# Kernel tuning notes

Measured on AMD Instinct MI355X. Metric: run time of the kernel, lower is better.

Reference implementation:

```python
"""Two layers of a hybrid decoder trunk with Griffin-style gated parallel token mixers.

Each layer:
  h   = RMSNorm(x)
  z   = h @ W_in   (single combined projection; columns split among the HGRN2 head group,
                    the sliding-window attention head group and the two branch gates)
  y_A = HGRN2 gated linear recurrence with state expansion (chunkwise), per-head RMSNorm,
        swish output gate, projected to D_MODEL
  y_B = causal sliding-window (128) GQA with QK-norm, ALiBi and learned per-head sinks,
        banded blocks, projected to D_MODEL
  x   = x + W_o (sigmoid(g_A) * y_A + sigmoid(g_B) * y_B)
  x   = x + W_down relu(W_up RMSNorm(x))^2
Input x: (BATCH, SEQ, D_MODEL) float32.  Output: (BATCH, SEQ, D_MODEL).
"""
import jax, jax.numpy as jnp
from jax import lax
import numpy as np

D_MODEL = 2048
BATCH = 2
SEQ = 16384
DEPTH = 2

HG_HEADS = 8
HG_KDIM = 128
HG_VDIM = 128
HG_QF = HG_HEADS * HG_KDIM
HG_WIDTH = HG_HEADS * HG_VDIM
HG_CHUNK = 64
AT_HEADS = 16
AT_KV_HEADS = 2
AT_HEAD_DIM = 64
AT_GROUP = AT_HEADS // AT_KV_HEADS
AT_WIDTH = AT_HEADS * AT_HEAD_DIM
AT_KV_WIDTH = AT_KV_HEADS * AT_HEAD_DIM
WINDOW = 128
BLOCK = 128
D_FF = 4 * D_MODEL
EPS = 1e-6

SPLIT_SIZES = (HG_QF, HG_QF, HG_WIDTH, HG_WIDTH, AT_WIDTH, AT_KV_WIDTH, AT_KV_WIDTH, D_MODEL, D_MODEL)
D_IN = sum(SPLIT_SIZES)


def rmsnorm(x, g):
    xf = x.astype(jnp.float32)
    y = xf * lax.rsqrt(jnp.mean(xf * xf, axis=-1, keepdims=True) + EPS)
    return (y * g.astype(jnp.float32)).astype(x.dtype)


def alibi_slopes(n):
    return jnp.asarray(2.0 ** (-8.0 * (np.arange(n, dtype=np.float32) + 1.0) / n), dtype=jnp.float32)


def hgrn2(q, f_logit, i, lb):
    """q, f_logit: (B,T,H*K); i: (B,T,H*V); lb: (H*K,) lower bound. Returns (B,T,H,V) float32."""
    bsz, t_len, _ = q.shape
    n_chunks = t_len // HG_CHUNK
    c = HG_CHUNK
    lb = lb.astype(jnp.float32)
    qf = jax.nn.silu(q.astype(jnp.float32))
    fg = lb + (1.0 - lb) * jax.nn.sigmoid(f_logit.astype(jnp.float32))
    kf = 1.0 - fg
    logf = jnp.log(fg)

    def chunks(a, d):
        return a.reshape(bsz, n_chunks, c, HG_HEADS, d).transpose(0, 1, 3, 2, 4)

    q_c = chunks(qf, HG_KDIM)
    k_c = chunks(kf, HG_KDIM)
    g_c = chunks(logf, HG_KDIM)
    v_c = chunks(i.astype(jnp.float32), HG_VDIM)
    cum = jnp.cumsum(g_c, axis=3)
    ref = cum[:, :, :, c // 2 - 1:c // 2]
    a = jnp.einsum('bnhck,bnhsk->bnhcs', q_c * jnp.exp(cum - ref), k_c * jnp.exp(ref - cum))
    causal = jnp.tril(jnp.ones((c, c), dtype=bool))
    a = jnp.where(causal, a, 0.0)
    o_intra = jnp.einsum('bnhcs,bnhsv->bnhcv', a, v_c)
    last = cum[:, :, :, -1:]
    q_out = q_c * jnp.exp(cum)
    k_state = k_c * jnp.exp(last - cum)
    decay_last = jnp.exp(last[:, :, :, 0, :])

    def step(state, xs):
        qo, ks, vs, dl = xs
        o = jnp.einsum('bhck,bhkv->bhcv', qo, state)
        state = dl[..., None] * state + jnp.einsum('bhck,bhcv->bhkv', ks, vs)
        return state, o

    xs = (jnp.moveaxis(q_out, 1, 0), jnp.moveaxis(k_state, 1, 0),
          jnp.moveaxis(v_c, 1, 0), jnp.moveaxis(decay_last, 1, 0))
    s0 = jnp.zeros((bsz, HG_HEADS, HG_KDIM, HG_VDIM), jnp.float32)
    _, o_inter = lax.scan(step, s0, xs)
    o = o_intra + jnp.moveaxis(o_inter, 0, 1)
    return o.transpose(0, 1, 3, 2, 4).reshape(bsz, t_len, HG_HEADS, HG_VDIM)


def swa_sinks(q, k, v, sinks):
    """q: (B,T,Hq,D); k, v: (B,T,Hkv,D); sinks: (Hq,). Causal window WINDOW, banded blocks."""
    bsz, t_len = q.shape[0], q.shape[1]
    nb = t_len // BLOCK
    qb = q.reshape(bsz, nb, BLOCK, AT_KV_HEADS, AT_GROUP, AT_HEAD_DIM)
    pad = jnp.zeros((bsz, BLOCK, AT_KV_HEADS, AT_HEAD_DIM), k.dtype)

    def band(a):
        ap = jnp.concatenate([pad, a], axis=1).reshape(bsz, nb + 1, BLOCK, AT_KV_HEADS, AT_HEAD_DIM)
        return jnp.concatenate([ap[:, :-1], ap[:, 1:]], axis=2)

    kb = band(k)
    vb = band(v)
    scale = AT_HEAD_DIM ** -0.5
    s = jnp.einsum('bnqhgd,bnkhd->bnhgqk', qb, kb).astype(jnp.float32) * scale
    qi = jnp.arange(BLOCK)[:, None]
    kj = jnp.arange(2 * BLOCK)[None, :]
    dist = qi + BLOCK - kj
    in_band = (dist >= 0) & (dist < WINDOW)
    blk = jnp.arange(nb)[:, None, None]
    valid = in_band[None] & ((blk > 0) | (kj[None] >= BLOCK))
    slopes = alibi_slopes(AT_HEADS)
    bias = -slopes[:, None, None] * dist.astype(jnp.float32)[None]
    s = s + bias.reshape(AT_KV_HEADS, AT_GROUP, BLOCK, 2 * BLOCK)[None, None]
    s = jnp.where(valid[None, :, None, None], s, -jnp.inf)
    sink = sinks.astype(jnp.float32).reshape(AT_KV_HEADS, AT_GROUP)[None, None, :, :, None, None]
    m = jnp.maximum(jnp.max(s, axis=-1, keepdims=True), sink)
    p = jnp.exp(s - m)
    p = p / (jnp.sum(p, axis=-1, keepdims=True) + jnp.exp(sink - m))
    o = jnp.einsum('bnhgqk,bnkhd->bnqhgd', p.astype(v.dtype), vb)
    return o.reshape(bsz, t_len, AT_WIDTH)


def setup_inputs(seed: int = 0) -> dict:
    key = jax.random.key(seed)
    ks = jax.random.split(key, 14)
    f32 = jnp.float32
    L = DEPTH
    return {
        "x": jax.random.normal(ks[0], (BATCH, SEQ, D_MODEL), f32),
        "norm_mix": 1.0 + 0.1 * jax.random.normal(ks[1], (L, D_MODEL), f32),
        "w_in": jax.random.normal(ks[2], (L, D_MODEL, D_IN), f32) * D_MODEL ** -0.5,
        "lb_logits": 0.5 * jax.random.normal(ks[3], (L, HG_QF), f32),
        "hg_norm": 1.0 + 0.1 * jax.random.normal(ks[4], (L, HG_VDIM), f32),
        "q_norm": 1.0 + 0.1 * jax.random.normal(ks[5], (L, AT_HEAD_DIM), f32),
        "k_norm": 1.0 + 0.1 * jax.random.normal(ks[6], (L, AT_HEAD_DIM), f32),
        "sinks": 0.5 * jax.random.normal(ks[7], (L, AT_HEADS), f32),
        "w_hg_out": jax.random.normal(ks[8], (L, HG_WIDTH, D_MODEL), f32) * HG_WIDTH ** -0.5,
        "w_at_out": jax.random.normal(ks[9], (L, AT_WIDTH, D_MODEL), f32) * AT_WIDTH ** -0.5,
        "w_out": jax.random.normal(ks[10], (L, D_MODEL, D_MODEL), f32) * D_MODEL ** -0.5,
        "norm_ffn": 1.0 + 0.1 * jax.random.normal(ks[11], (L, D_MODEL), f32),
        "w_up": jax.random.normal(ks[12], (L, D_MODEL, D_FF), f32) * D_MODEL ** -0.5,
        "w_down": jax.random.normal(ks[13], (L, D_FF, D_MODEL), f32) * (0.5 * D_FF ** -0.5),
    }


def reference(x, norm_mix, w_in, lb_logits, hg_norm, q_norm, k_norm, sinks,
              w_hg_out, w_at_out, w_out, norm_ffn, w_up, w_down):
    bsz, t_len, _ = x.shape
    lbp = jax.nn.softmax(lb_logits.astype(jnp.float32), axis=0)
    lower_bounds = jnp.cumsum(lbp, axis=0) - lbp[0:1]
    offsets = [int(v) for v in np.cumsum(SPLIT_SIZES)[:-1]]
    for l in range(DEPTH):
        h = rmsnorm(x, norm_mix[l])
        z = h @ w_in[l]
        hq, hf, hi, hgate, aq, ak, av, g_hg, g_at = jnp.split(z, offsets, axis=-1)
        o_hg = hgrn2(hq, hf, hi, lower_bounds[l]).astype(x.dtype)
        o_hg = rmsnorm(o_hg, hg_norm[l]) * jax.nn.silu(hgate.reshape(bsz, t_len, HG_HEADS, HG_VDIM))
        y_hg = o_hg.reshape(bsz, t_len, HG_WIDTH) @ w_hg_out[l]
        qa = rmsnorm(aq.reshape(bsz, t_len, AT_HEADS, AT_HEAD_DIM), q_norm[l])
        ka = rmsnorm(ak.reshape(bsz, t_len, AT_KV_HEADS, AT_HEAD_DIM), k_norm[l])
        va = av.reshape(bsz, t_len, AT_KV_HEADS, AT_HEAD_DIM)
        y_at = swa_sinks(qa, ka, va, sinks[l]) @ w_at_out[l]
        mixed = jax.nn.sigmoid(g_hg) * y_hg + jax.nn.sigmoid(g_at) * y_at
        x = x + mixed @ w_out[l]
        h2 = rmsnorm(x, norm_ffn[l])
        x = x + jnp.square(jax.nn.relu(h2 @ w_up[l])) @ w_down[l]
    return x
```

## Files before the change

kernel.hip:

```cpp
#include <hip/hip_runtime.h>
#include <hip/hip_cooperative_groups.h>
#include <cstdio>
#include <cstdint>
namespace cg = cooperative_groups;
namespace pg8 {
#define PG8_LAS __attribute__((address_space(3)))
typedef unsigned short bf16_t;
typedef short bf16x8 __attribute__((ext_vector_type(8)));
typedef float f32x4 __attribute__((ext_vector_type(4)));
typedef unsigned u32x4 __attribute__((ext_vector_type(4)));
constexpr int BM = 256, BK = 64, HALF = 128, HTB = HALF * BK * 2  , STAGE_BYTES = 8 * HTB, NXCD = 8, WGM = 8;

__host__ __device__ __forceinline__ int lds_byte(int r, int c) { const int st = (r >> 4) * 2 + (c >> 5), rr = r & 15, cc = c & 31, ob = rr * 64 + cc * 2; return st * 1024 + (ob ^ (((ob >> 9) & 1) << 5)); }
__host__ __device__ __forceinline__ void stage_rc(int b, int& R, int& C) { const int st = b / 1024, sb = b % 1024, swz = sb ^ (((sb >> 9) & 1) << 5); R = (st >> 1) * 16 + swz / 64; C = (st & 1) * 32 + (swz % 64) / 2; }
__host__ __device__ __forceinline__ int perm32(int rho) { const int n = rho >> 4, i = rho & 15; return 8 * (i >> 2) + 4 * n + (i & 3); }

struct Unit { int pm, pn; };
struct Gemm { const bf16_t* A; const bf16_t* Bt; int M, N, K; };

struct StaticOrder {
    int nM, nN, nwg, G, c;
    __host__ __device__ void init(int M, int N, int G_, int c_) { nM = M / BM; nN = N / BM; nwg = nM * nN; G = G_; c = c_; }
    __host__ __device__ bool next(int i, Unit& u) const {
        const long L = (long)i * G + c; if (L >= nwg) return false;
        int wgid = (int)L; { const int q = nwg / NXCD, r = nwg % NXCD, xcd = wgid % NXCD, off = wgid / NXCD; wgid = (xcd < r ? xcd * (q + 1) : r * (q + 1) + (xcd - r) * q) + off; }
        const int nig = WGM * nN, gid = wgid / nig, fm = gid * WGM, gsz = (nM - fm) < WGM ? (nM - fm) : WGM;
        u.pm = fm + ((wgid % nig) % gsz); u.pn = (wgid % nig) / gsz; return true;
    }
    __device__ __forceinline__ void a_ready(const Unit&) const {}
    __device__ __forceinline__ void done(const Unit&) const {}
};
__device__ __forceinline__ unsigned cvt_pk_bf16(float lo, float hi) { unsigned r; asm volatile("v_cvt_pk_bf16_f32 %0, %1, %2" : "=v"(r) : "v"(lo), "v"(hi)); return r; }
typedef float f32x2 __attribute__((ext_vector_type(2)));
template <class Epi, class Sched, bool ALIGN_EPI = false, bool SP2 = false>
__device__ __forceinline__ void gemm_phase(PG8_LAS unsigned char* lds, const Gemm g, const Sched& S, const Epi& E) {
    int tid_ = threadIdx.x; asm volatile("" : "+v"(tid_));
    const int tid = tid_, wid = __builtin_amdgcn_readfirstlane(tid >> 6), lane = tid & 63, wr = wid >> 2, wc = wid & 3, fr = lane & 15, fq = lane >> 4;
    const int K = g.K, nt = K / BK;
    unsigned voffA[2], voffB[2];
#pragma unroll
    for (int i = 0; i < 2; ++i) { int R, C; stage_rc(tid * 16 + i * 8192, R, C); const int Rb = Epi::PERM ? ((R & ~31) + perm32(R & 31)) : R;
        voffA[i] = (unsigned)(R * K + C) * 2u; voffB[i] = (unsigned)(Rb * K + C) * 2u; }
    const size_t kstep = (size_t)(BK * 2);
    const size_t hstep = (size_t)HALF * K * 2;
    const size_t tstep = 2 * hstep;
    const unsigned ldsw = (unsigned)wid * 1024u;
    const int aoff = lds_byte(wr * 64 + fr, fq * 8), boff = lds_byte(wc * 32 + fr, fq * 8);
#define PG8_SA(b, h) (((b) * 2 + (h)) * HTB)
#define PG8_SB(b, h) ((4 + (b) * 2 + (h)) * HTB)
#define PG8_STAGE(bufoff, gbase, voff) do { _Pragma("unroll") for (int _i = 0; _i < 2; ++_i) \
        __builtin_amdgcn_global_load_lds((const unsigned*)((const char*)(gbase) + (voff)[_i]), (PG8_LAS unsigned*)(lds + (bufoff) + ldsw + _i * 8192), 16, 0, 0); } while (0)
#define PG8_LDA(dst, b, h) do { _Pragma("unroll") for (int m = 0; m < 4; ++m) _Pragma("unroll") for (int k = 0; k < 2; ++k) dst[m][k] = *(const PG8_LAS bf16x8*)(lds + PG8_SA(b, h) + aoff + m * 2048 + k * 1024); } while (0)
#define PG8_LDB(dst, b, h) do { _Pragma("unroll") for (int n = 0; n < 2; ++n) _Pragma("unroll") for (int k = 0; k < 2; ++k) dst[n][k] = *(const PG8_LAS bf16x8*)(lds + PG8_SB(b, h) + boff + n * 2048 + k * 1024); } while (0)
#define PG8_MMA(ai, bj, At, Bt) do { __builtin_amdgcn_s_setprio(1); _Pragma("unroll") for (int m = 0; m < 4; ++m) _Pragma("unroll") for (int n = 0; n < 2; ++n) _Pragma("unroll") for (int k = 0; k < 2; ++k) \
        acc[ai][bj][m][n] = __builtin_amdgcn_mfma_f32_16x16x32_bf16(Bt[n][k], At[m][k], acc[ai][bj][m][n], 0, 0, 0); __builtin_amdgcn_s_setprio(0); } while (0)
#define PG8_WAIT_V(n) asm volatile("s_waitcnt vmcnt(" #n ")" ::: "memory")
#define PG8_WAIT_L(n) asm volatile("s_waitcnt lgkmcnt(" #n ")" ::: "memory")
#define PG8_BAR __builtin_amdgcn_s_barrier()
#define PG8_SCHED __builtin_amdgcn_sched_barrier(0)
    Unit cur, nxt; int ui = 0;
    if (!S.next(0, cur)) return;
    f32x4 acc[2][2][4][2];
#pragma unroll
    for (int a = 0; a < 2; ++a)
#pragma unroll
        for (int b = 0; b < 2; ++b)
#pragma unroll
            for (int m = 0; m < 4; ++m)
#pragma unroll
// ... 73 lines not shown
#undef PG8_SB
#undef PG8_STAGE
#undef PG8_LDA
#undef PG8_LDB
#undef PG8_MMA
#undef PG8_WAIT_V
#undef PG8_WAIT_L
#undef PG8_BAR
#undef PG8_SCHED
}
}

constexpr int BATCH = 2, SEQ = 16384, DM = 2048, MTOK = BATCH * SEQ;
constexpr int HGH = 8, HGD = 128, HGW = 1024;
constexpr int ATH = 16, ATD = 64, ATW = 1024, WIN = 128;
constexpr int DIN = 9472, DFF = 8192;
constexpr float EPSF = 1e-6f;

#define LAS __attribute__((address_space(3)))
typedef unsigned short bf16;
typedef float f32x4 __attribute__((ext_vector_type(4)));
typedef unsigned u32x4 __attribute__((ext_vector_type(4)));
typedef unsigned u32x2 __attribute__((ext_vector_type(2)));

__device__ __forceinline__ float sigm(float x) { return __builtin_amdgcn_rcpf(1.f + __expf(-x)); }
__device__ __forceinline__ float bflo(unsigned w) { return __uint_as_float(w << 16); }
__device__ __forceinline__ float bfhi(unsigned w) { return __uint_as_float(w & 0xffff0000u); }
typedef __bf16 bf16x2_t __attribute__((ext_vector_type(2)));
typedef float f32x2_t __attribute__((ext_vector_type(2)));
__device__ __forceinline__ unsigned pk2(float lo, float hi) { const f32x2_t v = {lo, hi}; const bf16x2_t b = __builtin_convertvector(v, bf16x2_t); return __builtin_bit_cast(unsigned, b); }

constexpr size_t WS_RS = 0;
constexpr size_t WS_LB = 131072;
constexpr size_t WS_PART = 262144;
constexpr size_t WS_W = WS_PART + (size_t)MTOK * 32 * 4;
constexpr size_t W_IN = 0, W_HG = W_IN + (size_t)DIN * DM * 2, W_AT = W_HG + (size_t)DM * HGW * 2, W_OUT = W_AT + (size_t)DM * ATW * 2,
                 W_UP = W_OUT + (size_t)DM * DM * 2, W_DN = W_UP + (size_t)DFF * DM * 2, W_LAYER = W_DN + (size_t)DM * DFF * 2;
constexpr size_t WS_XB = WS_W + 2 * W_LAYER;
constexpr size_t WS_Z = WS_XB + (size_t)MTOK * DM * 2;
constexpr size_t Z_QF = 0, Z_LOGF = Z_QF + (size_t)MTOK * 1024 * 2, Z_VI = Z_LOGF + (size_t)MTOK * 1024 * 4, Z_HGATE = Z_VI + (size_t)MTOK * 1024 * 2,
                 Z_AQ = Z_HGATE + (size_t)MTOK * 1024 * 2, Z_AKV = Z_AQ + (size_t)MTOK * 1024 * 2, Z_GH = Z_AKV + (size_t)MTOK * 256 * 2,
                 Z_GA = Z_GH + (size_t)MTOK * 2048 * 2, Z_END = Z_GA + (size_t)MTOK * 2048 * 2;
constexpr size_t Z_T1 = 0, Z_MIX = (size_t)MTOK * 2048 * 2;
constexpr size_t Z_U = 0;
constexpr size_t WS_END = WS_Z + Z_END;
static_assert(Z_MIX + (size_t)MTOK * 2048 * 2 <= Z_HGATE, "T1|MIX overlay");
static_assert((size_t)MTOK * DFF * 2 <= Z_END, "U overlay");
static_assert(WS_END <= 1073741824ull, "workspace");

constexpr int LDS_BYTES = 147456;
#ifndef PH
#define PH 0xFFFF
#endif
#define ON(k) ((PH >> (k)) & 1)

namespace pg8 {
struct EpiIn {
    static constexpr bool PERM = true, AFTER_DRAIN = false;
    const float* rs; const float* lb; unsigned char* Z;
    __device__ __forceinline__ void operator()(const f32x4 (&acc)[2][2][4][2], const Unit& u, int wr, int wc, int fr, int fq) const {
        const int pn = u.pn; int kind, ld, tb; size_t zo;
        if (pn < 4)       { kind = 0; zo = Z_QF;    ld = 1024; tb = pn * 256; }
        else if (pn < 8)  { kind = 1; zo = Z_LOGF;  ld = 1024; tb = (pn - 4) * 256; }
        else if (pn < 12) { kind = 2; zo = Z_VI;    ld = 1024; tb = (pn - 8) * 256; }
        else if (pn < 16) { kind = 0; zo = Z_HGATE; ld = 1024; tb = (pn - 12) * 256; }
        else if (pn < 20) { kind = 2; zo = Z_AQ;    ld = 1024; tb = (pn - 16) * 256; }
        else if (pn == 20){ kind = 2; zo = Z_AKV;   ld = 256;  tb = 0; }
        else if (pn < 29) { kind = 3; zo = Z_GH;    ld = 2048; tb = (pn - 21) * 256; }
        else              { kind = 3; zo = Z_GA;    ld = 2048; tb = (pn - 29) * 256; }
        const int row0 = u.pm * BM + wr * 64 + fr, col0 = tb + wc * 32 + 8 * fq;
        if (kind == 1) {
            float* LOGF = (float*)(Z + zo);
            f32x4 lbv[2][2];
#pragma unroll
            for (int bj = 0; bj < 2; ++bj)
#pragma unroll
                for (int n = 0; n < 2; ++n) lbv[bj][n] = *(const f32x4*)(lb + col0 + bj * HALF + 4 * n);
#pragma unroll
            for (int ai = 0; ai < 2; ++ai)
#pragma unroll
                for (int m = 0; m < 4; ++m) { const int row = row0 + ai * HALF + m * 16; const float s = rs[row]; float* rp = LOGF + (size_t)row * 1024 + col0;
#pragma unroll
                    for (int bj = 0; bj < 2; ++bj)
#pragma unroll
                        for (int n = 0; n < 2; ++n) { const f32x4 v = acc[ai][bj][m][n] * s; f32x4 o;
#pragma unroll
                            for (int e = 0; e < 4; ++e) { const float l = lbv[bj][n][e]; o[e] = __logf(l + (1.f - l) * sigm(v[e])); }
// ... 52 lines not shown
                    *(f32x4*)(out + off + bj * HALF) = o0; *(f32x4*)(out + off + bj * HALF + 4) = o1;
                    if (xb) { ss += (o0[0] * o0[0] + o0[1] * o0[1]) + (o0[2] * o0[2] + o0[3] * o0[3]) + (o1[0] * o1[0] + o1[1] * o1[1]) + (o1[2] * o1[2] + o1[3] * o1[3]);
                        u32x4 w; w.x = cvt_pk_bf16(o0[0], o0[1]); w.y = cvt_pk_bf16(o0[2], o0[3]); w.z = cvt_pk_bf16(o1[0], o1[1]); w.w = cvt_pk_bf16(o1[2], o1[3]);
                        *(u32x4*)(xb + off + bj * HALF) = w; } }
                if (xb) { ss += __shfl_xor(ss, 16); ss += __shfl_xor(ss, 32); if (fq == 0) part[(size_t)row * 32 + u.pn * 4 + wc] = ss; } }
    }
};
struct EpiUp {
    static constexpr bool PERM = true, AFTER_DRAIN = false;
    const float* rs; bf16_t* dst;
    __device__ __forceinline__ void operator()(const f32x4 (&acc)[2][2][4][2], const Unit& u, int wr, int wc, int fr, int fq) const {
        const int row0 = u.pm * BM + wr * 64 + fr, col0 = u.pn * BM + wc * 32 + 8 * fq;
#pragma unroll
        for (int ai = 0; ai < 2; ++ai)
#pragma unroll
            for (int m = 0; m < 4; ++m) { const int row = row0 + ai * HALF + m * 16; const float s = rs[row]; bf16_t* rp = dst + (size_t)row * DFF + col0;
#pragma unroll
                for (int bj = 0; bj < 2; ++bj) { f32x4 v0 = acc[ai][bj][m][0] * s, v1 = acc[ai][bj][m][1] * s;
#pragma unroll
                    for (int e = 0; e < 4; ++e) { const float a = fmaxf(v0[e], 0.f), b = fmaxf(v1[e], 0.f); v0[e] = a * a; v1[e] = b * b; }
                    u32x4 w; w.x = cvt_pk_bf16(v0[0], v0[1]); w.y = cvt_pk_bf16(v0[2], v0[3]); w.z = cvt_pk_bf16(v1[0], v1[1]); w.w = cvt_pk_bf16(v1[2], v1[3]);
                    *(u32x4*)(rp + bj * HALF) = w; } }
    }
};
}

__device__ __forceinline__ float wave_sum(float v) {
#pragma unroll
    for (int o = 1; o < 64; o <<= 1) v += __shfl_xor(v, o);
    return v;
}
__device__ __forceinline__ void transpose_item(const float* __restrict__ W, const float* __restrict__ gain, int K, int N, bf16* __restrict__ WT, LAS float* scr, int item, int lane) {
    const int nblk = N / 32, kb = item / nblk, nb = item % nblk, k0 = 64 * kb, n0 = 32 * nb;
#pragma unroll 8
    for (int i = 0; i < 32; ++i) { const int kk = 2 * i + (lane >> 5); const float g = gain ? gain[k0 + kk] : 1.f; scr[kk * 33 + (lane & 31)] = W[(size_t)(k0 + kk) * N + n0 + (lane & 31)] * g; }
    asm volatile("s_waitcnt lgkmcnt(0)" ::: "memory");
    const int c = lane & 7;
#pragma unroll
    for (int j = 0; j < 4; ++j) { const int n = (lane >> 3) + 8 * j; const LAS float* s = scr + (8 * c) * 33 + n;
        u32x4 o; o.x = pk2(s[0 * 33], s[1 * 33]); o.y = pk2(s[2 * 33], s[3 * 33]); o.z = pk2(s[4 * 33], s[5 * 33]); o.w = pk2(s[6 * 33], s[7 * 33]);
        *(u32x4*)(WT + (size_t)(n0 + n) * K + k0 + 8 * c) = o; }
    asm volatile("s_waitcnt lgkmcnt(0)" ::: "memory");
}

struct Args {
    const float *x, *norm_mix, *w_in, *lb_logits, *hg_norm, *q_norm, *k_norm, *sinks, *w_hg_out, *w_at_out, *w_out, *norm_ffn, *w_up, *w_down;
    float* out; unsigned char* ws;
};

__device__ __forceinline__ void hgrn2_seq(const bf16* __restrict__ QF, const float* __restrict__ LOGF, const bf16* __restrict__ VI, float* __restrict__ ORAW, int item, int tid) {
    const int bh = item >> 3, vs = item & 7, b = bh >> 3, h = bh & 7;
    const int lane = tid & 63, w = tid >> 6, kg = lane & 31, v = vs * 16 + w * 2 + (lane >> 5);
    const size_t rowbase = (size_t)b * SEQ;
    const int kc = h * 128 + kg * 4, vc = h * 128 + v;
    float S0 = 0.f, S1 = 0.f, S2 = 0.f, S3 = 0.f;
    f32x4 nlf[4]; u32x2 nq[4]; unsigned short nv[4];
#pragma unroll
    for (int j = 0; j < 4; ++j) { const size_t o = (rowbase + j) * 1024; nlf[j] = *(const f32x4*)(LOGF + o + kc); nq[j] = *(const u32x2*)(QF + o + kc); nv[j] = VI[o + vc]; }
    for (int t = 0; t < SEQ; t += 4) {
        f32x4 clf[4]; u32x2 cq[4]; unsigned short cv[4];
#pragma unroll
        for (int j = 0; j < 4; ++j) { clf[j] = nlf[j]; cq[j] = nq[j]; cv[j] = nv[j]; }
        if (t + 4 < SEQ) {
#pragma unroll
            for (int j = 0; j < 4; ++j) { const size_t o = (rowbase + t + 4 + j) * 1024; nlf[j] = *(const f32x4*)(LOGF + o + kc); nq[j] = *(const u32x2*)(QF + o + kc); nv[j] = VI[o + vc]; }
        }
#pragma unroll
        for (int j = 0; j < 4; ++j) {
// ... 281 lines not shown
#pragma unroll
        for (int a = 0; a < 10; ++a)
#pragma unroll
            for (int i = 0; i < 4; ++i) { const float p = __expf(s[a][i] - mx); s[a][i] = p; sum += p; }
        sum += __shfl_xor(sum, 16); sum += __shfl_xor(sum, 32); sum += __expf(sink - mx);
        const float inv = 1.f / sum;
        f32x4 o[4];
#pragma unroll
        for (int dt = 0; dt < 4; ++dt) o[dt] = (f32x4){0.f, 0.f, 0.f, 0.f};
#pragma unroll
        for (int kp = 0; kp < 5; ++kp) {
            const u32x4 pw = {pk2(s[2 * kp][0], s[2 * kp][1]), pk2(s[2 * kp][2], s[2 * kp][3]), pk2(s[2 * kp + 1][0], s[2 * kp + 1][1]), pk2(s[2 * kp + 1][2], s[2 * kp + 1][3])};
            const bf16x8 pb = __builtin_bit_cast(bf16x8, pw);
#pragma unroll
            for (int dt = 0; dt < 4; ++dt) {
                const u32x2 lo = *(const LAS u32x2*)(lds + AL_VT + ((16 * dt + r) * 216 + 16 * (qt + 2 * kp) + 4 * quad) * 2), hi = *(const LAS u32x2*)(lds + AL_VT + ((16 * dt + r) * 216 + 16 * (qt + 2 * kp + 1) + 4 * quad) * 2);
                const u32x4 vw = {lo.x, lo.y, hi.x, hi.y};
                o[dt] = MFMA16(__builtin_bit_cast(bf16x8, vw), pb, o[dt]); }
        }
#pragma unroll
        for (int dt = 0; dt < 4; ++dt) { u32x2 wv; wv.x = pk2(o[dt][0] * inv, o[dt][1] * inv); wv.y = pk2(o[dt][2] * inv, o[dt][3] * inv);
            *(u32x2*)(qbase + (size_t)iq * 1024 + 16 * dt + 4 * quad) = wv; }
    }
    __syncthreads();
}

__device__ __forceinline__ void rowstats_pass(const float* __restrict__ part, float* __restrict__ rs, int gtid, int NT) {
    for (int r = gtid; r < MTOK; r += NT) { const f32x4* p = (const f32x4*)(part + (size_t)r * 32); float s = 0.f;
#pragma unroll
        for (int j = 0; j < 8; ++j) { const f32x4 v = p[j]; s += (v[0] + v[1]) + (v[2] + v[3]); }
        rs[r] = rsqrtf(s * (1.f / DM) + EPSF); }
}

__device__ __forceinline__ const Args* kargs() { const Args* p = (const Args*)__builtin_amdgcn_kernarg_segment_ptr(); asm volatile("" : "+s"(p)); return p; }
#define ZP(off) (ka->ws + WS_Z + (off))
#define WL(off) ((const bf16*)(ka->ws + WS_W + (size_t)l * W_LAYER + (off)))
__global__ void __launch_bounds__(512, 2) fwd_mega(Args a_unused) {
    extern __shared__ __attribute__((aligned(16))) unsigned char lds_raw[];
    LAS unsigned char* lds = (LAS unsigned char*)lds_raw;
    cg::grid_group grid = cg::this_grid();
    const int G = gridDim.x, bx = blockIdx.x;
#define TIDS int tid_ = threadIdx.x; asm volatile("" : "+v"(tid_)); const int tid = tid_, lane = tid & 63, wave = __builtin_amdgcn_readfirstlane(tid >> 6), gw = bx * 8 + wave, NGW = G * 8, gtid = bx * 512 + tid, NT = G * 512; (void)lane; (void)gw; (void)NGW; (void)gtid; (void)NT;

    {
        const Args* ka = kargs(); TIDS
        unsigned char* ws = ka->ws; float* RS = (float*)(ws + WS_RS); float* LB = (float*)(ws + WS_LB); bf16* XB = (bf16*)(ws + WS_XB);
        LAS float* scr = (LAS float*)(lds + wave * 16384);
        constexpr int I_IN = (DM / 64) * (DIN / 32), I_HG = (HGW / 64) * (DM / 32), I_AT = (ATW / 64) * (DM / 32), I_OUT = (DM / 64) * (DM / 32), I_UP = (DM / 64) * (DFF / 32), I_DN = (DFF / 64) * (DM / 32);
        constexpr int I_LAYER = I_IN + I_HG + I_AT + I_OUT + I_UP + I_DN;
        for (int it = gw; it < 2 * I_LAYER; it += NGW) {
            const int l = it >= I_LAYER ? 1 : 0; int r = it - l * I_LAYER; unsigned char* wl = ws + WS_W + (size_t)l * W_LAYER;
            if (r < I_IN) { transpose_item(ka->w_in + (size_t)l * DM * DIN, ka->norm_mix + l * DM, DM, DIN, (bf16*)(wl + W_IN), scr, r, lane); continue; } r -= I_IN;
            if (r < I_HG) { transpose_item(ka->w_hg_out + (size_t)l * HGW * DM, nullptr, HGW, DM, (bf16*)(wl + W_HG), scr, r, lane); continue; } r -= I_HG;
            if (r < I_AT) { transpose_item(ka->w_at_out + (size_t)l * ATW * DM, nullptr, ATW, DM, (bf16*)(wl + W_AT), scr, r, lane); continue; } r -= I_AT;
            if (r < I_OUT) { transpose_item(ka->w_out + (size_t)l * DM * DM, nullptr, DM, DM, (bf16*)(wl + W_OUT), scr, r, lane); continue; } r -= I_OUT;
            if (r < I_UP) { transpose_item(ka->w_up + (size_t)l * DM * DFF, ka->norm_ffn + l * DM, DM, DFF, (bf16*)(wl + W_UP), scr, r, lane); continue; } r -= I_UP;
            transpose_item(ka->w_down + (size_t)l * DFF * DM, nullptr, DFF, DM, (bf16*)(wl + W_DN), scr, r, lane);
        }
        for (int c = gtid; c < 1024; c += NT) { LB[c] = 0.f; LB[1024 + c] = sigm(ka->lb_logits[1024 + c] - ka->lb_logits[c]); }
        const float* x = ka->x;
        for (int m = gw; m < MTOK; m += NGW) {
            const f32x4* xr = (const f32x4*)(x + (size_t)m * DM) + lane; f32x4 v[8]; float s = 0.f;
#pragma unroll
            for (int j = 0; j < 8; ++j) { v[j] = xr[64 * j]; s += (v[j][0] * v[j][0] + v[j][1] * v[j][1]) + (v[j][2] * v[j][2] + v[j][3] * v[j][3]); }
            s = wave_sum(s);
            if (lane == 0) RS[m] = rsqrtf(s * (1.f / DM) + EPSF);
            u32x2* o8 = (u32x2*)(XB + (size_t)m * DM) + lane;
#pragma unroll
            for (int j = 0; j < 8; ++j) { u32x2 w; w.x = pk2(v[j][0], v[j][1]); w.y = pk2(v[j][2], v[j][3]); o8[64 * j] = w; }
        }
    }
    grid.sync();

    for (int l = 0; l < 2; ++l) {
        if (ON(1)) {
            const Args* ka = kargs();
            pg8::Gemm g{(const bf16*)(ka->ws + WS_XB), WL(W_IN), MTOK, DIN, DM}; pg8::StaticOrder S; S.init(MTOK, DIN, G, bx);
            pg8::EpiIn E{(const float*)(ka->ws + WS_RS), (const float*)(ka->ws + WS_LB) + l * 1024, ka->ws + WS_Z};
            pg8::gemm_phase<pg8::EpiIn, pg8::StaticOrder, true, true>(lds, g, S, E);
        }
        grid.sync();
        {
            const Args* ka = kargs(); TIDS
            if (ON(2)) for (int item = bx; item < 4096; item += G) hgrn_a_item(lds, (const float*)ZP(Z_LOGF), (const bf16*)ZP(Z_VI), (bf16*)(ka->ws + WS_XB), (float*)(ka->ws + WS_PART), item, tid);
            if (ON(3)) qk_norm_pass((bf16*)ZP(Z_AQ), (bf16*)ZP(Z_AKV), ka->q_norm + l * 64, ka->k_norm + l * 64, gtid, NT);
        }
        grid.sync();
        {
            const Args* ka = kargs(); TIDS
            if (ON(2)) hgrn_scan((bf16*)(ka->ws + WS_XB), (const float*)(ka->ws + WS_PART), gtid, NT);
            if (ON(5)) for (int item = bx; item < 1024; item += G) attn_item(lds, (bf16*)ZP(Z_AQ), (const bf16*)ZP(Z_AKV), ka->sinks + l * 16, item, tid);
        }
        grid.sync();
        {
            const Args* ka = kargs(); TIDS
            if (ON(4)) for (int item = bx; item < 4096; item += G) hgrn_c_item(lds, (const bf16*)ZP(Z_QF), (const float*)ZP(Z_LOGF), (const bf16*)ZP(Z_VI), (const bf16*)(ka->ws + WS_XB), (bf16*)ZP(Z_HGATE), ka->hg_norm + l * 128, item, tid);
        }
        grid.sync();
        if (ON(6)) {
            const Args* ka = kargs();
            pg8::Gemm g{(const bf16*)ZP(Z_HGATE), WL(W_HG), MTOK, DM, HGW}; pg8::StaticOrder S; S.init(MTOK, DM, G, bx);
            pg8::EpiGate<0> E{(const bf16*)ZP(Z_GH), nullptr, (bf16*)ZP(Z_T1)};
            pg8::gemm_phase<pg8::EpiGate<0>, pg8::StaticOrder, true, true>(lds, g, S, E);
        }
        if (ON(7)) {
            const Args* ka = kargs();
            pg8::Gemm g{(const bf16*)ZP(Z_AQ), WL(W_AT), MTOK, DM, ATW}; pg8::StaticOrder S; S.init(MTOK, DM, G, bx);
            pg8::EpiGate<1> E{(const bf16*)ZP(Z_GA), (const bf16*)ZP(Z_T1), (bf16*)ZP(Z_MIX)};
            pg8::gemm_phase<pg8::EpiGate<1>, pg8::StaticOrder, true, true>(lds, g, S, E);
        }
        grid.sync();
        if (ON(8)) {
            const Args* ka = kargs();
            pg8::Gemm g{(const bf16*)ZP(Z_MIX), WL(W_OUT), MTOK, DM, DM}; pg8::StaticOrder S; S.init(MTOK, DM, G, bx);
            pg8::EpiRes E{l == 0 ? ka->x : (const float*)ka->out, ka->out, (bf16*)(ka->ws + WS_XB), (float*)(ka->ws + WS_PART)};
            pg8::gemm_phase<pg8::EpiRes, pg8::StaticOrder, true, true>(lds, g, S, E);
        }
        grid.sync();
        { const Args* ka = kargs(); TIDS rowstats_pass((const float*)(ka->ws + WS_PART), (float*)(ka->ws + WS_RS), gtid, NT); }
        grid.sync();
        if (ON(9)) {
            const Args* ka = kargs();
            pg8::Gemm g{(const bf16*)(ka->ws + WS_XB), WL(W_UP), MTOK, DFF, DM}; pg8::StaticOrder S; S.init(MTOK, DFF, G, bx);
            pg8::EpiUp E{(const float*)(ka->ws + WS_RS), (bf16*)ZP(Z_U)};
            pg8::gemm_phase<pg8::EpiUp, pg8::StaticOrder, true, true>(lds, g, S, E);
        }
        grid.sync();
        if (ON(10)) {
            const Args* ka = kargs();
            pg8::Gemm g{(const bf16*)ZP(Z_U), WL(W_DN), MTOK, DM, DFF}; pg8::StaticOrder S; S.init(MTOK, DM, G, bx);
            pg8::EpiRes E{ka->out, ka->out, l == 0 ? (bf16*)(ka->ws + WS_XB) : nullptr, (float*)(ka->ws + WS_PART)};
            pg8::gemm_phase<pg8::EpiRes, pg8::StaticOrder, true, true>(lds, g, S, E);
        }
        if (l == 0) { grid.sync(); { const Args* ka = kargs(); TIDS rowstats_pass((const float*)(ka->ws + WS_PART), (float*)(ka->ws + WS_RS), gtid, NT); } grid.sync(); }
    }
}

extern "C" void kernel_launch(void* const* d_in, const int* in_sizes, int n_in, void* d_out, int out_size, void* d_ws, size_t ws_size, hipStream_t stream) {
    static int grid = 0;
    if (grid == 0) {
        if (n_in != 14 || out_size != MTOK * DM || ws_size < WS_END) { fprintf(stderr, "kernel_launch: unexpected shapes (n_in %d out %d ws %zu need %zu)\n", n_in, out_size, ws_size, (size_t)WS_END); grid = -1; return; }
        int dev = 0, cus = 0, per_cu = 0;
        (void)hipGetDevice(&dev); (void)hipDeviceGetAttribute(&cus, hipDeviceAttributeMultiprocessorCount, dev);
        if (hipFuncSetAttribute((const void*)fwd_mega, hipFuncAttributeMaxDynamicSharedMemorySize, LDS_BYTES) != hipSuccess) { fprintf(stderr, "hipFuncSetAttribute failed\n"); grid = -1; return; }
        if (hipOccupancyMaxActiveBlocksPerMultiprocessor(&per_cu, (const void*)fwd_mega, 512, LDS_BYTES) != hipSuccess || per_cu < 1) { fprintf(stderr, "occupancy query: %d\n", per_cu); per_cu = 1; }
        (void)hipGetLastError();
        grid = cus * 1;
    }
    if (grid < 0) return;
    Args a{};
    a.x = (const float*)d_in[0]; a.norm_mix = (const float*)d_in[1]; a.w_in = (const float*)d_in[2]; a.lb_logits = (const float*)d_in[3]; a.hg_norm = (const float*)d_in[4];
    a.q_norm = (const float*)d_in[5]; a.k_norm = (const float*)d_in[6]; a.sinks = (const float*)d_in[7]; a.w_hg_out = (const float*)d_in[8]; a.w_at_out = (const float*)d_in[9];
    a.w_out = (const float*)d_in[10]; a.norm_ffn = (const float*)d_in[11]; a.w_up = (const float*)d_in[12]; a.w_down = (const float*)d_in[13];
    a.out = (float*)d_out; a.ws = (unsigned char*)d_ws;
    void* args[] = {&a};
    hipError_t e = hipLaunchCooperativeKernel((const void*)fwd_mega, dim3(grid), dim3(512), args, LDS_BYTES, stream);
    if (e != hipSuccess) fprintf(stderr, "cooperative launch failed: %s (grid %d)\n", hipGetErrorString(e), grid);
}
```

Before: 8.833 ms.

## Replace cooperative grid.sync with hierarchical per-XCD atomic barrier

Swaps every cooperative-groups grid.sync for a two-level barrier. Workgroups first arrive on a per-XCD counter, and one leader per XCD then meets the other leaders at a top-level counter, which is meant to cut cross-die atomic traffic and barrier latency. Thread IDs are now derived via mbcnt and kernel arguments are read through a constant address-space pointer. The weight transpose loads now go into registers before being scaled by a shuffled gain. The change also adds compile-time repeat and extra-sync macros for profiling, all off by default. It relies on a per-launch memset of the barrier words and on a spin timeout, which could hide a deadlock.

After: 8.431 ms. 4.6% less time.

```diff
diff --git a/kernel.hip b/kernel.hip
--- a/kernel.hip
+++ b/kernel.hip
@@ -19,10 +19,10 @@
 struct Gemm { const bf16_t* A; const bf16_t* Bt; int M, N, K; };
 
 struct StaticOrder {
-    int nM, nN, nwg, G, c;
-    __host__ __device__ void init(int M, int N, int G_, int c_) { nM = M / BM; nN = N / BM; nwg = nM * nN; G = G_; c = c_; }
+    int nM, nN, nwg, G, c, rep;
+    __host__ __device__ void init(int M, int N, int G_, int c_, int rep_ = 1) { nM = M / BM; nN = N / BM; nwg = nM * nN; G = G_; c = c_; rep = rep_; }
     __host__ __device__ bool next(int i, Unit& u) const {
-        const long L = (long)i * G + c; if (L >= nwg) return false;
+        int L = i * G + c; if (L >= nwg * rep) return false; if (L >= nwg) L -= nwg;
         int wgid = (int)L; { const int q = nwg / NXCD, r = nwg % NXCD, xcd = wgid % NXCD, off = wgid / NXCD; wgid = (xcd < r ? xcd * (q + 1) : r * (q + 1) + (xcd - r) * q) + off; }
         const int nig = WGM * nN, gid = wgid / nig, fm = gid * WGM, gsz = (nM - fm) < WGM ? (nM - fm) : WGM;
         u.pm = fm + ((wgid % nig) % gsz); u.pn = (wgid % nig) / gsz; return true;
@@ -33,8 +33,8 @@
 __device__ __forceinline__ unsigned cvt_pk_bf16(float lo, float hi) { unsigned r; asm volatile("v_cvt_pk_bf16_f32 %0, %1, %2" : "=v"(r) : "v"(lo), "v"(hi)); return r; }
 typedef float f32x2 __attribute__((ext_vector_type(2)));
 template <class Epi, class Sched, bool ALIGN_EPI = false, bool SP2 = false>
-__device__ __forceinline__ void gemm_phase(PG8_LAS unsigned char* lds, const Gemm g, const Sched& S, const Epi& E) {
-    int tid_ = threadIdx.x; asm volatile("" : "+v"(tid_));
+__device__ __forceinline__ void gemm_phase(PG8_LAS unsigned char* lds, const Gemm g, const Sched& S, const Epi& E, int tid_in) {
+    int tid_ = tid_in; asm volatile("" : "+v"(tid_));
     const int tid = tid_, wid = __builtin_amdgcn_readfirstlane(tid >> 6), lane = tid & 63, wr = wid >> 2, wc = wid & 3, fr = lane & 15, fq = lane >> 4;
     const int K = g.K, nt = K / BK;
     unsigned voffA[2], voffB[2];
@@ -174,6 +174,7 @@
 
 constexpr size_t WS_RS = 0;
 constexpr size_t WS_LB = 131072;
+constexpr size_t WS_BAR = 196608;
 constexpr size_t WS_PART = 262144;
 constexpr size_t WS_W = WS_PART + (size_t)MTOK * 32 * 4;
 constexpr size_t W_IN = 0, W_HG = W_IN + (size_t)DIN * DM * 2, W_AT = W_HG + (size_t)DM * HGW * 2, W_OUT = W_AT + (size_t)DM * ATW * 2,
@@ -195,6 +196,24 @@
 #define PH 0xFFFF
 #endif
 #define ON(k) ((PH >> (k)) & 1)
+#ifndef REP_G1
+#define REP_G1 1
+#endif
+#ifndef REP_G5
+#define REP_G5 1
+#endif
+#ifndef REP_G23
+#define REP_G23 1
+#endif
+#ifndef REP_P0
+#define REP_P0 1
+#endif
+#ifndef XSYNC
+#define XSYNC 0
+#endif
+#ifndef REP_HA
+#define REP_HA 1
+#endif
 
 namespace pg8 {
 struct EpiIn {
@@ -313,8 +332,12 @@
 }
 __device__ __forceinline__ void transpose_item(const float* __restrict__ W, const float* __restrict__ gain, int K, int N, bf16* __restrict__ WT, LAS float* scr, int item, int lane) {
     const int nblk = N / 32, kb = item / nblk, nb = item % nblk, k0 = 64 * kb, n0 = 32 * nb;
-#pragma unroll 8
-    for (int i = 0; i < 32; ++i) { const int kk = 2 * i + (lane >> 5); const float g = gain ? gain[k0 + kk] : 1.f; scr[kk * 33 + (lane & 31)] = W[(size_t)(k0 + kk) * N + n0 + (lane & 31)] * g; }
+    float wv[32];
+#pragma unroll
+    for (int i = 0; i < 32; ++i) { const int kk = 2 * i + (lane >> 5); wv[i] = W[(size_t)(k0 + kk) * N + n0 + (lane & 31)]; }
+    const float g0 = gain ? gain[k0 + (lane & 63)] : 1.f;
+#pragma unroll
+    for (int i = 0; i < 32; ++i) { const int kk = 2 * i + (lane >> 5); const float g = __shfl(g0, kk); scr[kk * 33 + (lane & 31)] = wv[i] * g; }
     asm volatile("s_waitcnt lgkmcnt(0)" ::: "memory");
     const int c = lane & 7;
 #pragma unroll
@@ -662,7 +685,78 @@
         rs[r] = rsqrtf(s * (1.f / DM) + EPSF); }
 }
 
-__device__ __forceinline__ const Args* kargs() { const Args* p = (const Args*)__builtin_amdgcn_kernarg_segment_ptr(); asm volatile("" : "+s"(p)); return p; }
+#define XB_TMO      128
+#define XB_XCNT(j)  (256  + 64 * (j))
+#define XB_XSUB(j)  (1280 + 64 * (j))
+#define XB_XGEN(j)  (2304 + 64 * (j))
+#define XB_TOP      3328
+#define XB_TOPGEN   3392
+#define XCD_BAR_WORDS 3456
+#define XB_SPIN_CAP (1u << 18)
+
+__device__ __forceinline__ unsigned xb_ld(unsigned* p)              { return __hip_atomic_load(p, __ATOMIC_RELAXED, __HIP_MEMORY_SCOPE_AGENT); }
+__device__ __forceinline__ unsigned xb_add(unsigned* p, unsigned v) { return __hip_atomic_fetch_add(p, v, __ATOMIC_RELAXED, __HIP_MEMORY_SCOPE_AGENT); }
+__device__ __forceinline__ unsigned xb_xcc_id() { return (unsigned)__builtin_amdgcn_s_getreg((3 << 11) | 20) & 0xFu; }
+#define XB_SPIN(cond, bar) do { unsigned _sp = 0; while (cond) { __builtin_amdgcn_s_sleep(1); \
+    if ((++_sp & 255u) == 0u) { if (xb_ld(&(bar)[XB_TMO])) break; if (_sp > XB_SPIN_CAP) { atomicAdd(&(bar)[XB_TMO], 1u); break; } } } } while (0)
+
+struct XcdBarrier {
+    unsigned* bar; unsigned x;
+    volatile LAS unsigned* st;
+};
+
+__device__ __forceinline__ XcdBarrier xcd_barrier_post(unsigned* bar, volatile LAS unsigned* st) {
+    XcdBarrier b; b.bar = bar; b.x = xb_xcc_id(); b.st = st;
+    if (threadIdx.x == 0) (void)xb_add(&bar[XB_XCNT(b.x)], 1u);
+    return b;
+}
+__device__ __forceinline__ void xcd_barrier_complete(unsigned* bar, unsigned x, unsigned& nloc, unsigned& nx) {
+    const unsigned G = gridDim.x * gridDim.y * gridDim.z;
+    unsigned sum, cnt, mine, sp = 0u;
+    for (;;) {
+        sum = 0u; cnt = 0u; mine = 0u;
+#pragma unroll
+        for (unsigned j = 0; j < 16; ++j) { const unsigned c = xb_ld(&bar[XB_XCNT(j)]); sum += c; cnt += (c > 0u) ? 1u : 0u; mine = (j == x) ? c : mine; }
+        if (sum == G) break;
+        __builtin_amdgcn_s_sleep(1);
+        if ((++sp & 255u) == 0u) { if (xb_ld(&bar[XB_TMO])) break; if (sp > XB_SPIN_CAP) { atomicAdd(&bar[XB_TMO], 1u); break; } }
+    }
+    nloc = mine > 0u ? mine : 1u; nx = cnt > 0u ? cnt : 1u;
+}
+
+__device__ __forceinline__ void xcd_barrier(const XcdBarrier& b, bool leader) {
+    asm volatile("s_waitcnt vmcnt(0)" ::: "memory");
+    __syncthreads();
+    if (leader) {
+        unsigned* bar = b.bar;
+        __builtin_amdgcn_s_waitcnt(0);
+        unsigned nloc = b.st[0], nx = b.st[1];
+        if (nloc == 0u) { xcd_barrier_complete(bar, b.x, nloc, nx); b.st[0] = nloc; b.st[1] = nx; }
+        const unsigned old = xb_add(&bar[XB_XSUB(b.x)], 1u);
+        const unsigned gen = old / nloc;
+        if (old + 1u == (gen + 1u) * nloc) {
+            __builtin_amdgcn_fence(__ATOMIC_RELEASE, "agent");
+            asm volatile("s_waitcnt vmcnt(0)" ::: "memory");
+            const unsigned og = xb_add(&bar[XB_TOP], 1u);
+            const unsigned tg = og / nx;
+            if (og + 1u == (tg + 1u) * nx) xb_add(&bar[XB_TOPGEN], 1u);
+            else XB_SPIN(xb_ld(&bar[XB_TOPGEN]) == tg, bar);
+            __builtin_amdgcn_fence(__ATOMIC_ACQUIRE, "agent");
+            xb_add(&bar[XB_XGEN(b.x)], 1u);
+            asm volatile("s_waitcnt vmcnt(0)" ::: "memory");
+        } else {
+            XB_SPIN(xb_ld(&bar[XB_XGEN(b.x)]) == gen, bar);
+            __builtin_amdgcn_fence(__ATOMIC_ACQUIRE, "agent");
+            asm volatile("s_waitcnt vmcnt(0)" ::: "memory");
+        }
+    }
+    __syncthreads();
+}
+
+constexpr int MISC_OFF = LDS_BYTES - 256;
+static_assert(MISC_OFF >= 141824 && MISC_OFF >= 131072, "LDS control words above every phase's LDS map");
+typedef const Args __attribute__((address_space(4)))* KArgsP;
+__device__ __forceinline__ KArgsP kargs() { KArgsP p = (KArgsP)__builtin_amdgcn_kernarg_segment_ptr(); asm volatile("" : "+s"(p)); return p; }
 #define ZP(off) (ka->ws + WS_Z + (off))
 #define WL(off) ((const bf16*)(ka->ws + WS_W + (size_t)l * W_LAYER + (off)))
 __global__ void __launch_bounds__(512, 2) fwd_mega(Args a_unused) {
@@ -670,10 +764,21 @@
     LAS unsigned char* lds = (LAS unsigned char*)lds_raw;
     cg::grid_group grid = cg::this_grid();
     const int G = gridDim.x, bx = blockIdx.x;
-#define TIDS int tid_ = threadIdx.x; asm volatile("" : "+v"(tid_)); const int tid = tid_, lane = tid & 63, wave = __builtin_amdgcn_readfirstlane(tid >> 6), gw = bx * 8 + wave, NGW = G * 8, gtid = bx * 512 + tid, NT = G * 512; (void)lane; (void)gw; (void)NGW; (void)gtid; (void)NT;
-
+    const int wave_s = __builtin_amdgcn_readfirstlane((int)threadIdx.x >> 6);
+#define MYTID() ((wave_s << 6) | (int)__builtin_amdgcn_mbcnt_hi(~0u, __builtin_amdgcn_mbcnt_lo(~0u, 0u)))
+    if (threadIdx.x < 2) ((volatile LAS unsigned*)(lds + MISC_OFF))[threadIdx.x] = 0u;
+    __syncthreads();
+    { KArgsP ka = kargs(); (void)xcd_barrier_post((unsigned*)(ka->ws + WS_BAR), (volatile LAS unsigned*)(lds + MISC_OFF)); }
+#define GSYNC() do { KArgsP ka_ = kargs(); XcdBarrier b_; b_.bar = (unsigned*)(ka_->ws + WS_BAR); b_.x = xb_xcc_id(); b_.st = (volatile LAS unsigned*)(lds + MISC_OFF); xcd_barrier(b_, MYTID() == 0); } while (0)
+#define TIDS int tid_ = MYTID(); asm volatile("" : "+v"(tid_)); const int tid = tid_, lane = tid & 63, wave = __builtin_amdgcn_readfirstlane(tid >> 6), gw = bx * 8 + wave, NGW = G * 8, gtid = bx * 512 + tid, NT = G * 512; (void)lane; (void)gw; (void)NGW; (void)gtid; (void)NT;
+
+#if REP_P0 > 1
+    int np0 = REP_P0; asm volatile("" : "+s"(np0));
+#pragma unroll 1
+    for (int rep0 = 0; rep0 < np0; ++rep0)
+#endif
     {
-        const Args* ka = kargs(); TIDS
+        KArgsP ka = kargs(); TIDS
         unsigned char* ws = ka->ws; float* RS = (float*)(ws + WS_RS); float* LB = (float*)(ws + WS_LB); bf16* XB = (bf16*)(ws + WS_XB);
         LAS float* scr = (LAS float*)(lds + wave * 16384);
         constexpr int I_IN = (DM / 64) * (DIN / 32), I_HG = (HGW / 64) * (DM / 32), I_AT = (ATW / 64) * (DM / 32), I_OUT = (DM / 64) * (DM / 32), I_UP = (DM / 64) * (DFF / 32), I_DN = (DFF / 64) * (DM / 32);
@@ -704,65 +809,75 @@
 
     for (int l = 0; l < 2; ++l) {
         if (ON(1)) {
-            const Args* ka = kargs();
-            pg8::Gemm g{(const bf16*)(ka->ws + WS_XB), WL(W_IN), MTOK, DIN, DM}; pg8::StaticOrder S; S.init(MTOK, DIN, G, bx);
+            KArgsP ka = kargs();
+            pg8::Gemm g{(const bf16*)(ka->ws + WS_XB), WL(W_IN), MTOK, DIN, DM}; pg8::StaticOrder S; S.init(MTOK, DIN, G, bx, REP_G1);
             pg8::EpiIn E{(const float*)(ka->ws + WS_RS), (const float*)(ka->ws + WS_LB) + l * 1024, ka->ws + WS_Z};
-            pg8::gemm_phase<pg8::EpiIn, pg8::StaticOrder, true, true>(lds, g, S, E);
-        }
-        grid.sync();
+            pg8::gemm_phase<pg8::EpiIn, pg8::StaticOrder, true, true>(lds, g, S, E, MYTID());
+        }
+        GSYNC();
+#if XSYNC > 0
+        { int nx = XSYNC; asm volatile("" : "+s"(nx));
+#pragma unroll 1
+          for (int i = 0; i < nx; ++i) GSYNC(); }
+#endif
         {
-            const Args* ka = kargs(); TIDS
+            KArgsP ka = kargs(); TIDS
+#if REP_HA > 1
+            int nha = REP_HA; asm volatile("" : "+s"(nha));
+#pragma unroll 1
+            for (int rha = 0; rha < nha; ++rha)
+#endif
             if (ON(2)) for (int item = bx; item < 4096; item += G) hgrn_a_item(lds, (const float*)ZP(Z_LOGF), (const bf16*)ZP(Z_VI), (bf16*)(ka->ws + WS_XB), (float*)(ka->ws + WS_PART), item, tid);
             if (ON(3)) qk_norm_pass((bf16*)ZP(Z_AQ), (bf16*)ZP(Z_AKV), ka->q_norm + l * 64, ka->k_norm + l * 64, gtid, NT);
         }
-        grid.sync();
+        GSYNC();
         {
-            const Args* ka = kargs(); TIDS
+            KArgsP ka = kargs(); TIDS
             if (ON(2)) hgrn_scan((bf16*)(ka->ws + WS_XB), (const float*)(ka->ws + WS_PART), gtid, NT);
             if (ON(5)) for (int item = bx; item < 1024; item += G) attn_item(lds, (bf16*)ZP(Z_AQ), (const bf16*)ZP(Z_AKV), ka->sinks + l * 16, item, tid);
         }
-        grid.sync();
+        GSYNC();
         {
-            const Args* ka = kargs(); TIDS
+            KArgsP ka = kargs(); TIDS
             if (ON(4)) for (int item = bx; item < 4096; item += G) hgrn_c_item(lds, (const bf16*)ZP(Z_QF), (const float*)ZP(Z_LOGF), (const bf16*)ZP(Z_VI), (const bf16*)(ka->ws + WS_XB), (bf16*)ZP(Z_HGATE), ka->hg_norm + l * 128, item, tid);
         }
-        grid.sync();
+        GSYNC();
         if (ON(6)) {
-            const Args* ka = kargs();
-            pg8::Gemm g{(const bf16*)ZP(Z_HGATE), WL(W_HG), MTOK, DM, HGW}; pg8::StaticOrder S; S.init(MTOK, DM, G, bx);
+            KArgsP ka = kargs();
+            pg8::Gemm g{(const bf16*)ZP(Z_HGATE), WL(W_HG), MTOK, DM, HGW}; pg8::StaticOrder S; S.init(MTOK, DM, G, bx, REP_G23);
             pg8::EpiGate<0> E{(const bf16*)ZP(Z_GH), nullptr, (bf16*)ZP(Z_T1)};
-            pg8::gemm_phase<pg8::EpiGate<0>, pg8::StaticOrder, true, true>(lds, g, S, E);
+            pg8::gemm_phase<pg8::EpiGate<0>, pg8::StaticOrder, true, true>(lds, g, S, E, MYTID());
         }
         if (ON(7)) {
-            const Args* ka = kargs();
-            pg8::Gemm g{(const bf16*)ZP(Z_AQ), WL(W_AT), MTOK, DM, ATW}; pg8::StaticOrder S; S.init(MTOK, DM, G, bx);
+            KArgsP ka = kargs();
+            pg8::Gemm g{(const bf16*)ZP(Z_AQ), WL(W_AT), MTOK, DM, ATW}; pg8::StaticOrder S; S.init(MTOK, DM, G, bx, REP_G23);
             pg8::EpiGate<1> E{(const bf16*)ZP(Z_GA), (const bf16*)ZP(Z_T1), (bf16*)ZP(Z_MIX)};
-            pg8::gemm_phase<pg8::EpiGate<1>, pg8::StaticOrder, true, true>(lds, g, S, E);
-        }
-        grid.sync();
+            pg8::gemm_phase<pg8::EpiGate<1>, pg8::StaticOrder, true, true>(lds, g, S, E, MYTID());
+        }
+        GSYNC();
         if (ON(8)) {
-            const Args* ka = kargs();
+            KArgsP ka = kargs();
             pg8::Gemm g{(const bf16*)ZP(Z_MIX), WL(W_OUT), MTOK, DM, DM}; pg8::StaticOrder S; S.init(MTOK, DM, G, bx);
             pg8::EpiRes E{l == 0 ? ka->x : (const float*)ka->out, ka->out, (bf16*)(ka->ws + WS_XB), (float*)(ka->ws + WS_PART)};
-            pg8::gemm_phase<pg8::EpiRes, pg8::StaticOrder, true, true>(lds, g, S, E);
-        }
-        grid.sync();
-        { const Args* ka = kargs(); TIDS rowstats_pass((const float*)(ka->ws + WS_PART), (float*)(ka->ws + WS_RS), gtid, NT); }
-        grid.sync();
+            pg8::gemm_phase<pg8::EpiRes, pg8::StaticOrder, true, true>(lds, g, S, E, MYTID());
+        }
+        GSYNC();
+        { KArgsP ka = kargs(); TIDS rowstats_pass((const float*)(ka->ws + WS_PART), (float*)(ka->ws + WS_RS), gtid, NT); }
+        GSYNC();
         if (ON(9)) {
-            const Args* ka = kargs();
-            pg8::Gemm g{(const bf16*)(ka->ws + WS_XB), WL(W_UP), MTOK, DFF, DM}; pg8::StaticOrder S; S.init(MTOK, DFF, G, bx);
+            KArgsP ka = kargs();
+            pg8::Gemm g{(const bf16*)(ka->ws + WS_XB), WL(W_UP), MTOK, DFF, DM}; pg8::StaticOrder S; S.init(MTOK, DFF, G, bx, REP_G5);
             pg8::EpiUp E{(const float*)(ka->ws + WS_RS), (bf16*)ZP(Z_U)};
-            pg8::gemm_phase<pg8::EpiUp, pg8::StaticOrder, true, true>(lds, g, S, E);
-        }
-        grid.sync();
+            pg8::gemm_phase<pg8::EpiUp, pg8::StaticOrder, true, true>(lds, g, S, E, MYTID());
+        }
+        GSYNC();
         if (ON(10)) {
-            const Args* ka = kargs();
+            KArgsP ka = kargs();
             pg8::Gemm g{(const bf16*)ZP(Z_U), WL(W_DN), MTOK, DM, DFF}; pg8::StaticOrder S; S.init(MTOK, DM, G, bx);
             pg8::EpiRes E{ka->out, ka->out, l == 0 ? (bf16*)(ka->ws + WS_XB) : nullptr, (float*)(ka->ws + WS_PART)};
-            pg8::gemm_phase<pg8::EpiRes, pg8::StaticOrder, true, true>(lds, g, S, E);
-        }
-        if (l == 0) { grid.sync(); { const Args* ka = kargs(); TIDS rowstats_pass((const float*)(ka->ws + WS_PART), (float*)(ka->ws + WS_RS), gtid, NT); } grid.sync(); }
+            pg8::gemm_phase<pg8::EpiRes, pg8::StaticOrder, true, true>(lds, g, S, E, MYTID());
+        }
+        if (l == 0) { GSYNC(); { KArgsP ka = kargs(); TIDS rowstats_pass((const float*)(ka->ws + WS_PART), (float*)(ka->ws + WS_RS), gtid, NT); } GSYNC(); }
     }
 }
 
@@ -778,6 +893,7 @@
         grid = cus * 1;
     }
     if (grid < 0) return;
+    (void)hipMemsetAsync((unsigned char*)d_ws + WS_BAR, 0, 16384, stream);
     Args a{};
     a.x = (const float*)d_in[0]; a.norm_mix = (const float*)d_in[1]; a.w_in = (const float*)d_in[2]; a.lb_logits = (const float*)d_in[3]; a.hg_norm = (const float*)d_in[4];
     a.q_norm = (const float*)d_in[5]; a.k_norm = (const float*)d_in[6]; a.sinks = (const float*)d_in[7]; a.w_hg_out = (const float*)d_in[8]; a.w_at_out = (const float*)d_in[9];
```
